# Optimization experiments

Measured on AMD Instinct MI355X. Metric: run time of the kernel, lower is better.

The kernel has to match this reference:

```python
import jax, jax.numpy as jnp
from jax import lax
import numpy as np

D_MODEL = 1024
BATCH = 8
SEQ = 4096
DEPTH = 2
DEC_BATCH = 4
DEC_SEQ = 8192

HEAD_DIM = 64
N_ATTN_HEADS = 8
ATTN_WIDTH = N_ATTN_HEADS * HEAD_DIM
DILATED_PATTERNS = ((128, 1), (512, 4), (2048, 16))
ROT_DIM = HEAD_DIM // 4
ROPE_THETA = 500000.0
N_DN_HEADS = 4
DN_HEAD_DIM = 128
DN_WIDTH = N_DN_HEADS * DN_HEAD_DIM
CHUNK = 64
CONV_K = 5
D_FF = 2816
IN_WIDTH = 3 * ATTN_WIDTH + 4 * DN_WIDTH + 4 * N_DN_HEADS
MIX_WIDTH = ATTN_WIDTH + DN_WIDTH
N_MOD = 9
EPS = 1e-6


def _rmsnorm(x, w):
    xf = x.astype(jnp.float32)
    y = xf * lax.rsqrt(jnp.mean(xf * xf, axis=-1, keepdims=True) + EPS)
    return (y * w.astype(jnp.float32)).astype(x.dtype)


def _l2norm(x):
    return x * lax.rsqrt(jnp.sum(x * x, axis=-1, keepdims=True) + EPS)


def _partial_rope(x):
    S = x.shape[1]
    half = ROT_DIM // 2
    inv = ROPE_THETA ** (-jnp.arange(half, dtype=jnp.float32) / half)
    ang = jnp.arange(S, dtype=jnp.float32)[:, None] * inv[None, :]
    cos = jnp.cos(ang)[None, :, None, :]
    sin = jnp.sin(ang)[None, :, None, :]
    xr = x[..., :ROT_DIM].astype(jnp.float32)
    x1, x2 = xr[..., :half], xr[..., half:]
    rot = jnp.concatenate([x1 * cos - x2 * sin, x2 * cos + x1 * sin], axis=-1).astype(x.dtype)
    return jnp.concatenate([rot, x[..., ROT_DIM:]], axis=-1)


def _dilated_window_attn(q, k, v, dilation, radius):
    B, S, H, Dh = q.shape
    L = S // dilation
    G = B * dilation

    def to_sub(t):
        return t.reshape(B, L, dilation, H, Dh).transpose(0, 2, 1, 3, 4).reshape(G, L, H, Dh)

    qs, ks, vs = to_sub(q), to_sub(k), to_sub(v)
    nb = -(-L // radius)
    Lp = nb * radius
    qb = jnp.pad(qs, ((0, 0), (0, Lp - L), (0, 0), (0, 0))).reshape(G, nb, radius, H, Dh)

    def kblocks(t):
        tp = jnp.pad(t, ((0, 0), (radius, Lp - L + radius), (0, 0), (0, 0))).reshape(G, nb + 2, radius, H, Dh)
        return jnp.concatenate([tp[:, :-2], tp[:, 1:-1], tp[:, 2:]], axis=2)

    kb, vb = kblocks(ks), kblocks(vs)
    qpos = np.arange(nb)[:, None] * radius + np.arange(radius)[None, :]
    kpos = np.arange(nb)[:, None] * radius - radius + np.arange(3 * radius)[None, :]
    valid = ((kpos[:, None, :] >= 0) & (kpos[:, None, :] < L)
             & (np.abs(qpos[:, :, None] - kpos[:, None, :]) <= radius))

    scores = jnp.einsum('gnqhd,gnkhd->gnhqk', qb, kb).astype(jnp.float32) * (Dh ** -0.5)
    scores = jnp.where(valid[None, :, None], scores, -1e30)
    m = jnp.max(scores, axis=-1, keepdims=True)
    p = jnp.exp(scores - m)
    denom = jnp.sum(p, axis=-1, keepdims=True)
    o = jnp.einsum('gnhqk,gnkhd->gnhqd', p, vb.astype(jnp.float32)) / denom
    lse = (m + jnp.log(denom))[..., 0]

    o = o.transpose(0, 1, 3, 2, 4).reshape(G, Lp, H, Dh)[:, :L]
    o = o.reshape(B, dilation, L, H, Dh).transpose(0, 2, 1, 3, 4).reshape(B, S, H, Dh)
    lse = lse.transpose(0, 1, 3, 2).reshape(G, Lp, H)[:, :L]
    lse = lse.reshape(B, dilation, L, H).transpose(0, 2, 1, 3).reshape(B, S, H)
    return o, lse


def _short_conv(x, w):
    S = x.shape[1]
    pad = CONV_K // 2
    xp = jnp.pad(x, ((0, 0), (pad, pad), (0, 0)))
    y = xp[:, 0:S] * w[0]
    for j in range(1, CONV_K):
        y = y + xp[:, j:j + S] * w[j]
    return jax.nn.silu(y)


def _gated_delta_chunked(q, k, v, g, beta):
    B, S, H, Dk = q.shape
    Dv = v.shape[-1]
    N = S // CHUNK

    def chunks(t):
        return t.reshape(B, N, CHUNK, H, t.shape[-1]).transpose(1, 0, 3, 2, 4)

    qc, kc, vc = chunks(q), chunks(k), chunks(v)
    gc = jnp.cumsum(g.reshape(B, N, CHUNK, H).transpose(1, 0, 3, 2), axis=-1)
    bc = beta.reshape(B, N, CHUNK, H).transpose(1, 0, 3, 2)
    lower = np.tril(np.ones((CHUNK, CHUNK), dtype=bool))
    strict = np.tril(np.ones((CHUNK, CHUNK), dtype=bool), -1)
    decay = jnp.exp(jnp.where(lower, gc[..., :, None] - gc[..., None, :], -jnp.inf))
    kbeta = kc * bc[..., None]
    A = jnp.where(strict, jnp.einsum('nbhid,nbhjd->nbhij', kbeta, kc) * decay, 0.0)
    eye = jnp.eye(CHUNK, dtype=jnp.float32)
    T = lax.linalg.triangular_solve(eye + A, jnp.broadcast_to(eye, A.shape), left_side=True, lower=True)
    u = T @ (vc * bc[..., None])
    w = T @ (kbeta * jnp.exp(gc)[..., None])
    qk = jnp.einsum('nbhid,nbhjd->nbhij', qc, kc) * decay

    def step(state, xs):
        q_i, k_i, u_i, w_i, qk_i, g_i = xs
        v_new = u_i - w_i @ state
        o = (q_i * jnp.exp(g_i)[..., None]) @ state + qk_i @ v_new
        g_last = g_i[..., -1]
        k_dec = k_i * jnp.exp(g_last[..., None] - g_i)[..., None]
        state = state * jnp.exp(g_last)[..., None, None] + jnp.einsum('bhcd,bhce->bhde', k_dec, v_new)
        return state, o

    state0 = jnp.zeros((B, H, Dk, Dv), jnp.float32)
    _, o = lax.scan(step, state0, (qc, kc, u, w, qk, gc))
    return o.transpose(1, 0, 3, 2, 4).reshape(B, S, H, Dv)


def _mixer(h, w_in, conv_w, a_log, dt_bias, dn_norm, w_out):
    B, S, _ = h.shape
    proj = h @ w_in
    aq, ak, av, dn_qkv, z, a, b = jnp.split(
        proj, [ATTN_WIDTH, 2 * ATTN_WIDTH, 3 * ATTN_WIDTH, 3 * ATTN_WIDTH + 3 * DN_WIDTH,
               3 * ATTN_WIDTH + 4 * DN_WIDTH, 3 * ATTN_WIDTH + 4 * DN_WIDTH + 2 * N_DN_HEADS], axis=-1)

    aq = _partial_rope(aq.reshape(B, S, N_ATTN_HEADS, HEAD_DIM))
    ak = _partial_rope(ak.reshape(B, S, N_ATTN_HEADS, HEAD_DIM))
    av = av.reshape(B, S, N_ATTN_HEADS, HEAD_DIM)
    outs, lses = [], []
    for window, dil in DILATED_PATTERNS:
        o_g, lse_g = _dilated_window_attn(aq, ak, av, dil, window // (2 * dil))
        outs.append(o_g)
        lses.append(lse_g)
    wts = jax.nn.softmax(jnp.stack(lses, axis=0), axis=0)
    attn = jnp.sum(wts[..., None] * jnp.stack(outs, axis=0), axis=0)
    attn = attn.reshape(B, S, ATTN_WIDTH).astype(h.dtype)

    qkv = _short_conv(dn_qkv, conv_w).astype(jnp.float32)
    dq, dk, dv = jnp.split(qkv, 3, axis=-1)
    dq = _l2norm(dq.reshape(B, S, N_DN_HEADS, DN_HEAD_DIM)) * (DN_HEAD_DIM ** -0.5)
    dk = _l2norm(dk.reshape(B, S, N_DN_HEADS, DN_HEAD_DIM))
    dv = dv.reshape(B, S, N_DN_HEADS, DN_HEAD_DIM)
    a = a.astype(jnp.float32).reshape(B, S, 2, N_DN_HEADS)
    g = -jnp.exp(a_log.astype(jnp.float32)) * jax.nn.softplus(a + dt_bias.astype(jnp.float32))
    beta = jax.nn.sigmoid(b.astype(jnp.float32).reshape(B, S, 2, N_DN_HEADS))
    o_f = _gated_delta_chunked(dq, dk, dv, g[:, :, 0], beta[:, :, 0])
    flip = lambda t: jnp.flip(t, axis=1)
    o_b = flip(_gated_delta_chunked(flip(dq), flip(dk), flip(dv), flip(g[:, :, 1]), flip(beta[:, :, 1])))
    o = o_f + o_b
    zf = z.astype(jnp.float32).reshape(B, S, N_DN_HEADS, DN_HEAD_DIM)
    o = o * lax.rsqrt(jnp.mean(o * o, axis=-1, keepdims=True) + EPS) * dn_norm.astype(jnp.float32) * jax.nn.silu(zf)
    dn = o.reshape(B, S, DN_WIDTH).astype(h.dtype)

    return jnp.concatenate([attn, dn], axis=-1) @ w_out


def _swiglu(h, w_gate, w_up, w_down):
    return (jax.nn.silu(h @ w_gate) * (h @ w_up)) @ w_down


def _trunk(x, c, ada_w, ada_b, norm_ffn1, ffn1_w_gate, ffn1_w_up, ffn1_w_down, norm_mix, w_in, conv_w,
           a_log, dt_bias, dn_norm, w_out, norm_ffn2, ffn2_w_gate, ffn2_w_up, ffn2_w_down, norm_final):
    sc = jax.nn.silu(c)
    for l in range(DEPTH):
        mod = (sc @ ada_w[l] + ada_b[l])[:, None, :]
        sh1, sc1, gt1, sh2, sc2, gt2, sh3, sc3, gt3 = jnp.split(mod, N_MOD, axis=-1)
        h = _rmsnorm(x, norm_ffn1[l]) * (1 + sc1) + sh1
        x = x + 0.5 * gt1 * _swiglu(h, ffn1_w_gate[l], ffn1_w_up[l], ffn1_w_down[l])
        h = _rmsnorm(x, norm_mix[l]) * (1 + sc2) + sh2
        x = x + gt2 * _mixer(h, w_in[l], conv_w[l], a_log[l], dt_bias[l], dn_norm[l], w_out[l])
        h = _rmsnorm(x, norm_ffn2[l]) * (1 + sc3) + sh3
        x = x + 0.5 * gt3 * _swiglu(h, ffn2_w_gate[l], ffn2_w_up[l], ffn2_w_down[l])
    return _rmsnorm(x, norm_final)


def setup_inputs(seed: int = 0) -> dict:
    key = jax.random.key(seed)
    ks = jax.random.split(key, 24)
    f32 = jnp.float32
    D, F = D_MODEL, D_FF
    nrm = lambda k, shape, scale: jax.random.normal(k, shape, f32) * scale
    gain = lambda k, shape: 1.0 + 0.02 * jax.random.normal(k, shape, f32)
    dt = jnp.exp(jax.random.uniform(ks[13], (DEPTH, 2, N_DN_HEADS), f32, np.log(1e-3), np.log(1e-1)))
    return {
        "x_prompt": nrm(ks[0], (BATCH, SEQ, D), 1.0),
        "x_sample": nrm(ks[1], (DEC_BATCH, DEC_SEQ, D), 1.0),
        "c_prompt": nrm(ks[2], (BATCH, D), 1.0),
        "c_sample": nrm(ks[3], (DEC_BATCH, D), 1.0),
        "ada_w": nrm(ks[4], (DEPTH, D, N_MOD * D), D ** -0.5),
        "ada_b": nrm(ks[5], (DEPTH, N_MOD * D), 0.02),
        "norm_ffn1": gain(ks[6], (DEPTH, D)),
        "ffn1_w_gate": nrm(ks[7], (DEPTH, D, F), D ** -0.5),
        "ffn1_w_up": nrm(ks[8], (DEPTH, D, F), D ** -0.5),
        "ffn1_w_down": nrm(ks[9], (DEPTH, F, D), F ** -0.5),
        "norm_mix": gain(ks[10], (DEPTH, D)),
        "w_in": nrm(ks[11], (DEPTH, D, IN_WIDTH), D ** -0.5),
        "conv_w": nrm(ks[12], (DEPTH, CONV_K, 3 * DN_WIDTH), CONV_K ** -0.5),
        "a_log": jnp.log(jax.random.uniform(ks[14], (DEPTH, 2, N_DN_HEADS), f32, 1.0, 16.0)),
        "dt_bias": dt + jnp.log(-jnp.expm1(-dt)),
        "dn_norm": gain(ks[15], (DEPTH, DN_HEAD_DIM)),
        "w_out": nrm(ks[16], (DEPTH, MIX_WIDTH, D), MIX_WIDTH ** -0.5),
        "norm_ffn2": gain(ks[17], (DEPTH, D)),
        "ffn2_w_gate": nrm(ks[18], (DEPTH, D, F), D ** -0.5),
        "ffn2_w_up": nrm(ks[19], (DEPTH, D, F), D ** -0.5),
        "ffn2_w_down": nrm(ks[20], (DEPTH, F, D), F ** -0.5),
        "norm_final": gain(ks[21], (D,)),
    }


def reference(x_prompt, x_sample, c_prompt, c_sample, ada_w, ada_b, norm_ffn1, ffn1_w_gate, ffn1_w_up,
              ffn1_w_down, norm_mix, w_in, conv_w, a_log, dt_bias, dn_norm, w_out, norm_ffn2, ffn2_w_gate,
              ffn2_w_up, ffn2_w_down, norm_final):
    y_prompt = _trunk(x_prompt, c_prompt, ada_w, ada_b, norm_ffn1, ffn1_w_gate, ffn1_w_up, ffn1_w_down,
                      norm_mix, w_in, conv_w, a_log, dt_bias, dn_norm, w_out, norm_ffn2, ffn2_w_gate,
                      ffn2_w_up, ffn2_w_down, norm_final)
    y_sample = _trunk(x_sample, c_sample, ada_w, ada_b, norm_ffn1, ffn1_w_gate, ffn1_w_up, ffn1_w_down,
                      norm_mix, w_in, conv_w, a_log, dt_bias, dn_norm, w_out, norm_ffn2, ffn2_w_gate,
                      ffn2_w_up, ffn2_w_down, norm_final)
    return (y_prompt, y_sample)
```

## Files before the change

### kernel.hip

```cpp
#include <hip/hip_runtime.h>
#include <hip/hip_cooperative_groups.h>
#include <cstdio>
#include <cstdint>
namespace cg = cooperative_groups;
namespace pg8 {
#define PG8_LAS __attribute__((address_space(3)))
typedef unsigned short bf16_t;
typedef short bf16x8 __attribute__((ext_vector_type(8)));
typedef float f32x4 __attribute__((ext_vector_type(4)));
typedef unsigned u32x4 __attribute__((ext_vector_type(4)));
constexpr int BM = 256, BK = 64, HALF = 128, HTB = HALF * BK * 2  , STAGE_BYTES = 8 * HTB, NXCD = 8, WGM = 8;

__host__ __device__ __forceinline__ int lds_byte(int r, int c) { const int st = (r >> 4) * 2 + (c >> 5), rr = r & 15, cc = c & 31, ob = rr * 64 + cc * 2; return st * 1024 + (ob ^ (((ob >> 9) & 1) << 5)); }
__host__ __device__ __forceinline__ void stage_rc(int b, int& R, int& C) { const int st = b / 1024, sb = b % 1024, swz = sb ^ (((sb >> 9) & 1) << 5); R = (st >> 1) * 16 + swz / 64; C = (st & 1) * 32 + (swz % 64) / 2; }
__host__ __device__ __forceinline__ int perm32(int rho) { const int n = rho >> 4, i = rho & 15; return 8 * (i >> 2) + 4 * n + (i & 3); }

struct Unit { int pm, pn; };
struct Gemm { const bf16_t* A; const bf16_t* Bt; int M, N, K; };

struct StaticOrder {
    int nM, nN, nwg, G, c;
    __host__ __device__ void init(int M, int N, int G_, int c_) { nM = M / BM; nN = N / BM; nwg = nM * nN; G = G_; c = c_; }
    __host__ __device__ bool next(int i, Unit& u) const {
        const long L = (long)i * G + c; if (L >= nwg) return false;
        int wgid = (int)L; { const int q = nwg / NXCD, r = nwg % NXCD, xcd = wgid % NXCD, off = wgid / NXCD; wgid = (xcd < r ? xcd * (q + 1) : r * (q + 1) + (xcd - r) * q) + off; }
        const int nig = WGM * nN, gid = wgid / nig, fm = gid * WGM, gsz = (nM - fm) < WGM ? (nM - fm) : WGM;
        u.pm = fm + ((wgid % nig) % gsz); u.pn = (wgid % nig) / gsz; return true;
    }
    __device__ __forceinline__ void a_ready(const Unit&) const {}
    __device__ __forceinline__ void done(const Unit&) const {}
};
typedef __bf16 bf16x2_t __attribute__((ext_vector_type(2)));
typedef float f32x2_t __attribute__((ext_vector_type(2)));
__device__ __forceinline__ unsigned cvt_pk_bf16(float lo, float hi) { unsigned r; asm volatile("v_cvt_pk_bf16_f32 %0, %1, %2" : "=v"(r) : "v"(lo), "v"(hi)); return r; }
__device__ __forceinline__ unsigned cvt_pk_bf16_cv(float lo, float hi) { const f32x2_t v = {lo, hi}; const bf16x2_t b = __builtin_convertvector(v, bf16x2_t); return __builtin_bit_cast(unsigned, b); }
__device__ __forceinline__ int otid() { int t = threadIdx.x; asm volatile("" : "+v"(t)); return t; }
__device__ __forceinline__ float silu_f(float v) { return v * __builtin_amdgcn_rcpf(1.0f + __expf(-v)); }

#define EPI_PIN(p) asm volatile("" : "+v"(p))
struct EpiSwiGLU {
    static constexpr bool PERM = true, AFTER_DRAIN = false;
    bf16_t* O; int ldc;
    __device__ __forceinline__ void operator()(const f32x4 (&acc)[2][2][4][2], const Unit& u, int wr, int wc, int fr, int fq) const {
        const int row0 = u.pm * BM + wr * 64 + fr, col0 = u.pn * 128 + wc * 32 + 8 * fq;
        bf16_t* rowp = O + (size_t)row0 * ldc + col0;
#pragma unroll
        for (int ai = 0; ai < 2; ++ai) {
#pragma unroll
            for (int m = 0; m < 4; ++m) {
                const f32x4 g0 = acc[ai][0][m][0], g1 = acc[ai][0][m][1], u0 = acc[ai][1][m][0], u1 = acc[ai][1][m][1];
                u32x4 w;
                w.x = cvt_pk_bf16(silu_f(g0[0]) * u0[0], silu_f(g0[1]) * u0[1]); w.y = cvt_pk_bf16(silu_f(g0[2]) * u0[2], silu_f(g0[3]) * u0[3]);
                w.z = cvt_pk_bf16(silu_f(g1[0]) * u1[0], silu_f(g1[1]) * u1[1]); w.w = cvt_pk_bf16(silu_f(g1[2]) * u1[2], silu_f(g1[3]) * u1[3]);
                *(u32x4*)rowp = w;
                rowp += (size_t)16 * ldc; EPI_PIN(rowp);
            }
            rowp += (size_t)64 * ldc; EPI_PIN(rowp);
        }
    }
};
struct EpiResid {
    static constexpr bool PERM = false, AFTER_DRAIN = false;
    const float* xin; float* xout; const float* gate; float scale; int half;
    __device__ __forceinline__ void operator()(const f32x4 (&acc)[2][2][4][2], const Unit& u, int wr, int wc, int fr, int fq) const {
        const int row0 = u.pm * BM + wr * 64 + fr, col0 = u.pn * BM + wc * 32 + 4 * fq;
        const int batch = half ? 8 + (u.pm >> 5) : (u.pm >> 4);
        const float* gp = gate + (size_t)batch * 9216 + col0;
        f32x4 gv[2][2];
#pragma unroll
        for (int bj = 0; bj < 2; ++bj)
#pragma unroll
            for (int n = 0; n < 2; ++n) gv[bj][n] = *(const f32x4*)(gp + bj * HALF + n * 16) * scale;
        const float* xp = xin + (size_t)row0 * 1024 + col0; float* op = xout + (size_t)row0 * 1024 + col0;
#pragma unroll
        for (int ai = 0; ai < 2; ++ai) {
#pragma unroll
            for (int m = 0; m < 4; ++m) {
#pragma unroll
                for (int bj = 0; bj < 2; ++bj)
#pragma unroll
                    for (int n = 0; n < 2; ++n) { const f32x4 xi = *(const f32x4*)(xp + bj * HALF + n * 16); *(f32x4*)(op + bj * HALF + n * 16) = xi + gv[bj][n] * acc[ai][bj][m][n]; }
                xp += 16 * 1024; op += 16 * 1024; EPI_PIN(xp); EPI_PIN(op);
                asm volatile("" ::: "memory"); }
            xp += 64 * 1024; op += 64 * 1024; EPI_PIN(xp); EPI_PIN(op);
        }
    }
};
struct EpiProj {
    static constexpr bool PERM = true, AFTER_DRAIN = false;
    static constexpr size_t OFF_PA = (size_t)144 << 20, OFF_PD = (size_t)272 << 20, OFF_Z = (size_t)240 << 20;
    unsigned char* wsb; float* AB; const float* rope; int smask;
    __device__ __forceinline__ void operator()(const f32x4 (&acc)[2][2][4][2], const Unit& u, int wr, int wc, int fr, int fq) const {
        const int row0 = u.pm * BM + wr * 64 + fr, pn = u.pn;
        if (pn < 14) {
            const size_t poff = pn < 6 ? OFF_PA : (pn < 12 ? OFF_PD : OFF_Z); bf16_t* P = (bf16_t*)(wsb + poff); const int ldp = pn < 12 ? 1536 : 512;
            const int col0 = (pn < 6 ? pn : (pn < 12 ? pn - 6 : pn - 12)) * 256 + wc * 32 + 8 * fq;
            const bool rot = (pn < 4) && ((wc & 1) == 0) && (fq < 2);
            const float sgn = (fq & 1) ? 1.f : -1.f;
            bf16_t* rowp = P + (size_t)row0 * ldp + col0; int row = row0;
#pragma unroll
            for (int ai = 0; ai < 2; ++ai) {
#pragma unroll
                for (int m = 0; m < 4; ++m) {
                    f32x4 c0 = {0.f, 0.f, 0.f, 0.f}, c1 = c0, s0 = c0, s1 = c0;
                    if (pn < 4) { const float* rp = rope + (size_t)(row & smask) * 16; c0 = *(const f32x4*)rp; c1 = *(const f32x4*)(rp + 4); s0 = *(const f32x4*)(rp + 8); s1 = *(const f32x4*)(rp + 12); }
#pragma unroll
                    for (int bj = 0; bj < 2; ++bj) { f32x4 v0 = acc[ai][bj][m][0], v1 = acc[ai][bj][m][1];
                        if (pn < 4) { f32x4 p0, p1;
#pragma unroll
                            for (int j = 0; j < 4; ++j) { p0[j] = __shfl_xor(v0[j], 16); p1[j] = __shfl_xor(v1[j], 16); }
                            const f32x4 r0 = v0 * c0 + sgn * (p0 * s0), r1 = v1 * c1 + sgn * (p1 * s1);
                            if (rot) { v0 = r0; v1 = r1; } }
                        u32x4 w; w.x = cvt_pk_bf16(v0[0], v0[1]); w.y = cvt_pk_bf16(v0[2], v0[3]); w.z = cvt_pk_bf16(v1[0], v1[1]); w.w = cvt_pk_bf16(v1[2], v1[3]);
                        *(u32x4*)(rowp + bj * HALF) = w; }
                    rowp += (size_t)16 * ldp; row += 16; EPI_PIN(rowp); EPI_PIN(row);
                    asm volatile("" ::: "memory"); }
                rowp += (size_t)64 * ldp; row += 64; EPI_PIN(rowp); EPI_PIN(row);
            }
        } else {
            if (wc == 0 && fq < 2) {
                float* ap = AB + (size_t)row0 * 16 + 8 * fq;
#pragma unroll
                for (int ai = 0; ai < 2; ++ai) {
#pragma unroll
                    for (int m = 0; m < 4; ++m) { *(f32x4*)ap = acc[ai][0][m][0]; *(f32x4*)(ap + 4) = acc[ai][0][m][1]; ap += 16 * 16; EPI_PIN(ap); }
                    ap += 64 * 16; EPI_PIN(ap); }
            }
        }
    }
};

template <class Epi, class Sched, bool ALIGN_EPI = false, bool SP2 = false>
__device__ __forceinline__ void gemm_phase(PG8_LAS unsigned char* lds, const Gemm g, const Sched& S, const Epi& E) {
    const int tid = otid(), wid = __builtin_amdgcn_readfirstlane(tid >> 6), lane = tid & 63, wr = wid >> 2, wc = wid & 3, fr = lane & 15, fq = lane >> 4;
    const int K = g.K, nt = K / BK;
    unsigned voffA[2], voffB[2];
#pragma unroll
    for (int i = 0; i < 2; ++i) { int R, C; stage_rc(tid * 16 + i * 8192, R, C); const int Rb = Epi::PERM ? ((R & ~31) + perm32(R & 31)) : R;
        voffA[i] = (unsigned)(R * K + C) * 2u; voffB[i] = (unsigned)(Rb * K + C) * 2u; }
    const size_t kstep = (size_t)(BK * 2);
    const size_t hstep = (size_t)HALF * K * 2;
    const size_t tstep = 2 * hstep;
    const unsigned ldsw = (unsigned)wid * 1024u;
    const int aoff = lds_byte(wr * 64 + fr, fq * 8), boff = lds_byte(wc * 32 + fr, fq * 8);
#define PG8_SA(b, h) (((b) * 2 + (h)) * HTB)
#define PG8_SB(b, h) ((4 + (b) * 2 + (h)) * HTB)
#define PG8_STAGE(bufoff, gbase, voff) do { _Pragma("unroll") for (int _i = 0; _i < 2; ++_i) \
        __builtin_amdgcn_global_load_lds((const unsigned*)((const char*)(gbase) + (voff)[_i]), (PG8_LAS unsigned*)(lds + (bufoff) + ldsw + _i * 8192), 16, 0, 0); } while (0)
#define PG8_LDA(dst, b, h) do { _Pragma("unroll") for (int m = 0; m < 4; ++m) _Pragma("unroll") for (int k = 0; k < 2; ++k) dst[m][k] = *(const PG8_LAS bf16x8*)(lds + PG8_SA(b, h) + aoff + m * 2048 + k * 1024); } while (0)
#define PG8_LDB(dst, b, h) do { _Pragma("unroll") for (int n = 0; n < 2; ++n) _Pragma("unroll") for (int k = 0; k < 2; ++k) dst[n][k] = *(const PG8_LAS bf16x8*)(lds + PG8_SB(b, h) + boff + n * 2048 + k * 1024); } while (0)
#define PG8_MMA(ai, bj, At, Bt) do { __builtin_amdgcn_s_setprio(1); _Pragma("unroll") for (int m = 0; m < 4; ++m) _Pragma("unroll") for (int n = 0; n < 2; ++n) _Pragma("unroll") for (int k = 0; k < 2; ++k) \
        acc[ai][bj][m][n] = __builtin_amdgcn_mfma_f32_16x16x32_bf16(Bt[n][k], At[m][k], acc[ai][bj][m][n], 0, 0, 0); __builtin_amdgcn_s_setprio(0); } while (0)
#define PG8_WAIT_V(n) asm volatile("s_waitcnt vmcnt(" #n ")" ::: "memory")
#define PG8_WAIT_L(n) asm volatile("s_waitcnt lgkmcnt(" #n ")" ::: "memory")
#define PG8_BAR __builtin_amdgcn_s_barrier()
#define PG8_SCHED __builtin_amdgcn_sched_barrier(0)
    Unit cur, nxt; int ui = 0;
    if (!S.next(0, cur)) return;
    f32x4 acc[2][2][4][2];
#pragma unroll
    for (int a = 0; a < 2; ++a)
#pragma unroll
        for (int b = 0; b < 2; ++b)
// ... 63 lines not shown
            for (int b = 0; b < 2; ++b)
#pragma unroll
                for (int m = 0; m < 4; ++m)
#pragma unroll
                    for (int n = 0; n < 2; ++n) acc[a][b][m][n] = (f32x4){0.f, 0.f, 0.f, 0.f};
        cur = nxt; cA = nA; cB = nB; ++ui;
        if constexpr (ALIGN_EPI) { if (wr == 1) PG8_BAR; }
    }
    PG8_WAIT_V(0);
    if constexpr (!ALIGN_EPI) { if (wr == 0) PG8_BAR; }
    PG8_BAR;
    if constexpr (Epi::AFTER_DRAIN) { E.fused(acc, cur, wr, wc, fr, fq, lds, wid, lane); S.done(cur); }
#undef PG8_SA
#undef PG8_SB
#undef PG8_STAGE
#undef PG8_LDA
#undef PG8_LDB
#undef PG8_MMA
#undef PG8_WAIT_V
#undef PG8_WAIT_L
#undef PG8_BAR
#undef PG8_SCHED
}
}

#define LAS __attribute__((address_space(3)))
typedef unsigned short bf16;
typedef short bf16x8 __attribute__((ext_vector_type(8)));
typedef short s16x4 __attribute__((ext_vector_type(4)));
typedef float f32x4 __attribute__((ext_vector_type(4)));
typedef unsigned v4u __attribute__((ext_vector_type(4)));
typedef unsigned v2u __attribute__((ext_vector_type(2)));
#define MFMA16(a, b, c) __builtin_amdgcn_mfma_f32_16x16x32_bf16((a), (b), (c), 0, 0, 0)
#define CAT8(lo, hi) __builtin_shufflevector((lo), (hi), 0, 1, 2, 3, 4, 5, 6, 7)
#define LDS_WAIT() asm volatile("s_waitcnt lgkmcnt(0)" ::: "memory")

constexpr int D = 1024, FF = 2816, MH = 32768, NPROJ = 3840, INW = 3600;
constexpr float EPS = 1e-6f;
constexpr size_t MiB = 1u << 20;
constexpr size_t WS_MOD = 1 * MiB, WS_ROPE = 2 * MiB;
constexpr size_t WS_WGU1 = 4 * MiB, WS_WD1 = 15 * MiB, WS_WIN = 15 * MiB + 5632 * 1024, WS_WOUT = 28 * MiB, WS_WGU2 = 30 * MiB, WS_WD2 = 41 * MiB;
constexpr size_t WS_H = 48 * MiB, WS_DQ = 48 * MiB, WS_DK = 80 * MiB, WS_DV = 112 * MiB, WS_OF = 80 * MiB, WS_OB = 112 * MiB;
constexpr size_t WS_ACT = 112 * MiB, WS_PA = 144 * MiB, WS_Z = 240 * MiB, WS_CH = 272 * MiB, WS_PD = 272 * MiB, WS_OG = 272 * MiB, WS_LSE = 368 * MiB, WS_MIX = 374 * MiB;
constexpr size_t WS_AB = 496 * MiB, WS_GB = 498 * MiB, WS_GC = 500 * MiB, WS_END = 501 * MiB;
constexpr int LDS_BYTES = 163840;
constexpr int CHJOB = 57344;

__device__ __forceinline__ float bf2f(unsigned short v) { return __uint_as_float(((unsigned)v) << 16); }
__device__ __forceinline__ float bflo(unsigned w) { return __uint_as_float(w << 16); }
__device__ __forceinline__ float bfhi(unsigned w) { return __uint_as_float(w & 0xffff0000u); }
__device__ __forceinline__ unsigned pk2(float lo, float hi) { return pg8::cvt_pk_bf16(lo, hi); }
__device__ __forceinline__ float opaque_one() { float o = 1.0f; asm volatile("" : "+v"(o)); return o; }
__device__ __forceinline__ float silu(float v) { return v * __builtin_amdgcn_rcpf(1.0f + __expf(-v)); }
__device__ __forceinline__ float wave_sum(float v) {
#pragma unroll
    for (int o = 1; o < 64; o <<= 1) v += __shfl_xor(v, o);
    return v;
}
__device__ __forceinline__ bf16x8 pack8(const f32x4 a, const f32x4 b) {
    v4u w; w.x = pk2(a[0], a[1]); w.y = pk2(a[2], a[3]); w.z = pk2(b[0], b[1]); w.w = pk2(b[2], b[3]);
    return __builtin_bit_cast(bf16x8, w);
}
__device__ __forceinline__ bf16x8 pack8cv(const f32x4 a, const f32x4 b) {
    v4u w; w.x = pg8::cvt_pk_bf16_cv(a[0], a[1]); w.y = pg8::cvt_pk_bf16_cv(a[2], a[3]); w.z = pg8::cvt_pk_bf16_cv(b[0], b[1]); w.w = pg8::cvt_pk_bf16_cv(b[2], b[3]);
    return __builtin_bit_cast(bf16x8, w);
}
__device__ __forceinline__ f32x4 ld_bf4(const bf16* p) { const v2u w = *(const v2u*)p; return (f32x4){bflo(w.x), bfhi(w.x), bflo(w.y), bfhi(w.y)}; }

__device__ __forceinline__ void ph_mod(const float* c_prompt, const float* c_sample, const float* ada_w, const float* ada_b, float* MOD, LAS unsigned char* lds) {
    const int tid = pg8::otid(), lane = tid & 63, wave = tid >> 6;
    LAS float* sc = (LAS float*)lds;
    LAS float* red = (LAS float*)(lds + 49152);
    for (int i = tid; i < 12 * 1024; i += 512) { const int b = i >> 10, k = i & 1023; const float v = b < 8 ? c_prompt[b * 1024 + k] : c_sample[(b - 8) * 1024 + k]; sc[i] = silu(v); }
    __syncthreads();
    const int cl = tid & 7, kg = tid >> 3;
    for (int item = blockIdx.x; item < 576; item += gridDim.x) {
        const int layer = item / 288, cg32 = item % 288, col = cg32 * 32 + cl * 4;
        float acc[12][4];
#pragma unroll
        for (int b = 0; b < 12; ++b)
#pragma unroll
            for (int j = 0; j < 4; ++j) acc[b][j] = 0.f;
        const float* wp = ada_w + (size_t)layer * 1024 * 9216 + col;
#pragma unroll 4
        for (int kk = 0; kk < 16; ++kk) { const int k = kg * 16 + kk; const f32x4 w = *(const f32x4*)(wp + (size_t)k * 9216);
#pragma unroll
            for (int b = 0; b < 12; ++b) { const float s = sc[b * 1024 + k];
#pragma unroll
                for (int j = 0; j < 4; ++j) acc[b][j] += s * w[j]; } }
#pragma unroll
        for (int b = 0; b < 12; ++b)
#pragma unroll
            for (int j = 0; j < 4; ++j) { float v = acc[b][j]; v += __shfl_xor(v, 8); v += __shfl_xor(v, 16); v += __shfl_xor(v, 32); if ((lane >> 3) == 0) red[(wave * 8 + cl) * 48 + b * 4 + j] = v; }
        __syncthreads();
        if (tid < 384) { const int b = tid >> 5, c = tid & 31; float s = 0.f;
#pragma unroll
            for (int w = 0; w < 8; ++w) s += red[(w * 8 + (c >> 2)) * 48 + b * 4 + (c & 3)];
            MOD[(size_t)(layer * 12 + b) * 9216 + cg32 * 32 + c] = s + ada_b[layer * 9216 + cg32 * 32 + c]; }
        __syncthreads();
    }
}
__device__ __forceinline__ void ph_rope(float* ROPE) {
    for (int idx = blockIdx.x * 512 + pg8::otid(); idx < 8192 * 8; idx += gridDim.x * 512) {
        const int s = idx >> 3, i = idx & 7;
        const float inv = exp2f(-(float)i * 0.125f * 18.931568569324174f);
        const float ang = (float)s * inv;
// ... 73 lines not shown
        const float rstd = __builtin_amdgcn_rsqf(wave_sum(s) * (1.f / D) + EPS);
#pragma unroll
        for (int j = 0; j < 4; ++j) xr[64 * j] = v[j] * rstd * A[j];
    }
}
__device__ __forceinline__ void ph_dnpre(const bf16* PD, const float* AB, const float* conv_w, const float* a_log, const float* dt_bias,
                                         bf16* DQ, bf16* DK, bf16* DV, float* GB, int S) {
    const int tid_ = pg8::otid(), lane = tid_ & 63, wave = tid_ >> 6;
    const int gw = blockIdx.x * 8 + wave, NGW = gridDim.x * 8;
    for (int t0 = gw * 16; t0 < MH; t0 += NGW * 16) {
        const int s0 = t0 & (S - 1);
        for (int part = 0; part < 3; ++part) {
            const bf16* src = PD + part * 512 + lane * 8;
            bf16* dst = (part == 0 ? DQ : (part == 1 ? DK : DV)) + lane * 8;
            f32x4 w[5][2];
#pragma unroll
            for (int j = 0; j < 5; ++j) { const float* wp = conv_w + j * 1536 + part * 512 + lane * 8; w[j][0] = *(const f32x4*)wp; w[j][1] = *(const f32x4*)(wp + 4); }
            v4u r0, r1, r2, r3, r4;
            const v4u zero = {0u, 0u, 0u, 0u};
#define ROWLD(off) (((unsigned)(s0 + (off)) < (unsigned)S) ? *(const v4u*)(src + (size_t)(t0 + (off)) * 1536) : zero)
            r0 = ROWLD(-2); r1 = ROWLD(-1); r2 = ROWLD(0); r3 = ROWLD(1);
            for (int i = 0; i < 16; ++i) {
                r4 = ROWLD(i + 2);
                f32x4 y0, y1;
#define TAP(rr, j, first) { const f32x4 a = {bflo(rr.x), bfhi(rr.x), bflo(rr.y), bfhi(rr.y)}, b = {bflo(rr.z), bfhi(rr.z), bflo(rr.w), bfhi(rr.w)}; \
                    if (first) { y0 = a * w[j][0]; y1 = b * w[j][1]; } else { y0 += a * w[j][0]; y1 += b * w[j][1]; } }
                TAP(r0, 0, true) TAP(r1, 1, false) TAP(r2, 2, false) TAP(r3, 3, false) TAP(r4, 4, false)
#undef TAP
#pragma unroll
                for (int e = 0; e < 4; ++e) { y0[e] = silu(y0[e]); y1[e] = silu(y1[e]); }
                if (part < 2) {
                    float ss = (y0.x * y0.x + y0.y * y0.y) + (y0.z * y0.z + y0.w * y0.w) + (y1.x * y1.x + y1.y * y1.y) + (y1.z * y1.z + y1.w * y1.w);
                    ss += __shfl_xor(ss, 1); ss += __shfl_xor(ss, 2); ss += __shfl_xor(ss, 4); ss += __shfl_xor(ss, 8);
                    const float scl = __builtin_amdgcn_rsqf(ss + EPS) * (part == 0 ? 0.08838834764831845f : 1.0f);
                    y0 *= scl; y1 *= scl;
                }
                v4u o; o.x = pk2(y0.x, y0.y); o.y = pk2(y0.z, y0.w); o.z = pk2(y1.x, y1.y); o.w = pk2(y1.z, y1.w);
                *(v4u*)(dst + (size_t)(t0 + i) * 512) = o;
                r0 = r1; r1 = r2; r2 = r3; r3 = r4;
            }
#undef ROWLD
        }
#pragma unroll
        for (int jj = 0; jj < 4; ++jj) { const int idx = lane + 64 * jj, tok = t0 + (idx >> 4), c = idx & 15; const float v = AB[(size_t)tok * 16 + c];
            float res;
            if (c < 8) { const float xx = v + dt_bias[c]; const float sp = fmaxf(xx, 0.f) + __logf(1.0f + __expf(-fabsf(xx))); res = -__expf(a_log[c]) * sp; }
            else res = __builtin_amdgcn_rcpf(1.0f + __expf(-v));
            GB[(size_t)tok * 16 + c] = res; }
    }
}
__device__ __forceinline__ void ph_attn(const bf16* P, bf16* OG, float* LSE, int S, int lgS, LAS unsigned char* lds) {
    const int tid = pg8::otid(), lane = tid & 63, wave = tid >> 6, l15 = lane & 15, g = lane >> 4;
    const float one = opaque_one();
    LAS unsigned char* KL = lds; LAS unsigned char* VT = lds + 41472;
    for (int u = blockIdx.x; u < 3 * 8 * 256; u += gridDim.x) {
        const int tb = u & 255, h = (u >> 8) & 7, p = u >> 11;
        const int lgd = 2 * p, L = S >> lgd, nb = L >> 7, bps = S >> 7;
        const int seq = tb >> (lgS - 7), lb = tb & (bps - 1);
        const int r = lb / nb, ib = lb - r * nb, i0 = ib << 7;
        const int seqbase = seq << lgS;
        __syncthreads();
        for (int idx = tid; idx < 288 * 8; idx += 512) {
            const int kl = idx >> 3, pc = idx & 7, ik = i0 - 64 + kl;
            v4u kv = {0u, 0u, 0u, 0u}, vv = kv;
            if (ik >= 0 && ik < L) { const bf16* src = P + (size_t)(seqbase + (ik << lgd) + r) * 1536 + h * 64 + pc * 8; kv = *(const v4u*)(src + 512); vv = *(const v4u*)(src + 1024); }
            *(LAS v4u*)(KL + kl * 144 + pc * 16) = kv;
#pragma unroll
            for (int e = 0; e < 8; ++e) { const unsigned wv = vv[e >> 1]; *(LAS unsigned short*)(VT + (pc * 8 + e) * 592 + kl * 2) = (unsigned short)((e & 1) ? (wv >> 16) : (wv & 0xffffu)); }
        }
        __syncthreads();
        const int iq = i0 + 16 * wave + l15, tokq = seqbase + (iq << lgd) + r;
        bf16x8 qf[2];
#pragma unroll
        for (int ks = 0; ks < 2; ++ks) qf[ks] = *(const bf16x8*)(P + (size_t)tokq * 1536 + h * 64 + 32 * ks + 8 * g);
        f32x4 acc[4];
#pragma unroll
        for (int dt = 0; dt < 4; ++dt) acc[dt] = (f32x4){0.f, 0.f, 0.f, 0.f};
        float m = -1e30f, lsum = 0.f;
        for (int s = 0; s < 5; ++s) {
            const int kl0 = 16 * wave + 32 * s;
            f32x4 c[2];
#pragma unroll
            for (int t = 0; t < 2; ++t) { c[t] = (f32x4){0.f, 0.f, 0.f, 0.f};
#pragma unroll
                for (int ks = 0; ks < 2; ++ks) { const bf16x8 a = *(const LAS bf16x8*)(KL + (kl0 + 16 * t + l15) * 144 + (32 * ks + 8 * g) * 2); c[t] = MFMA16(a, qf[ks], c[t]); } }
            float sc[8]; float mx = -1e30f;
#pragma unroll
            for (int t = 0; t < 2; ++t)
#pragma unroll
                for (int rg = 0; rg < 4; ++rg) { const int ik = i0 - 64 + kl0 + 16 * t + 4 * g + rg, dl = ik - iq;
                    const bool valid = (ik >= 0) && (ik < L) && (dl <= 64) && (dl >= -64);
                    const float sv = valid ? c[t][rg] * 0.18033688011112042f : -1e30f; sc[t * 4 + rg] = sv; mx = fmaxf(mx, sv); }
            mx = fmaxf(mx, __shfl_xor(mx, 16)); mx = fmaxf(mx, __shfl_xor(mx, 32));
            const float mn = fmaxf(m, mx), alpha = __builtin_amdgcn_exp2f(m - mn); m = mn;
            float ps = 0.f; f32x4 p0, p1;
#pragma unroll
            for (int e = 0; e < 4; ++e) { p0[e] = __builtin_amdgcn_exp2f(sc[e] - mn); p1[e] = __builtin_amdgcn_exp2f(sc[4 + e] - mn); ps += p0[e] + p1[e]; }
            lsum = lsum * alpha + ps;
            const bf16x8 pf = pack8(p0 * one, p1 * one);
#pragma unroll
            for (int dt = 0; dt < 4; ++dt) { acc[dt] *= alpha;
                const s16x4 lo = *(const LAS s16x4*)(VT + (16 * dt + l15) * 592 + (kl0 + 4 * g) * 2), hi = *(const LAS s16x4*)(VT + (16 * dt + l15) * 592 + (kl0 + 16 + 4 * g) * 2);
                acc[dt] = MFMA16(CAT8(lo, hi), pf, acc[dt]); }
        }
        lsum += __shfl_xor(lsum, 16); lsum += __shfl_xor(lsum, 32);
        const float inv = 1.0f / lsum;
        bf16* og = OG + ((size_t)p * MH + tokq) * 512 + h * 64 + 4 * g;
#pragma unroll
        for (int dt = 0; dt < 4; ++dt) { v2u w; w.x = pk2(acc[dt][0] * inv, acc[dt][1] * inv); w.y = pk2(acc[dt][2] * inv, acc[dt][3] * inv); *(v2u*)(og + 16 * dt) = w; }
        if (g == 0) LSE[((size_t)p * MH + tokq) * 8 + h] = (m + __log2f(lsum)) * 0.6931471805599453f;
    }
}
__device__ __forceinline__ void ph_chunk(const bf16* DQ, const bf16* DK, const bf16* DV, const float* GB, unsigned char* CH, float* GC, int S, int lgS, LAS unsigned char* lds) {
    const int tid_ = pg8::otid(), lane = tid_ & 63, wave = tid_ >> 6, l15 = lane & 15, g = lane >> 4;
    const float one = opaque_one();
    LAS unsigned char* wl = lds + wave * 18432;
    LAS float* Al = (LAS float*)wl; LAS float* gcs = (LAS float*)(wl + 17408); LAS float* bts = gcs + 64;
    LAS bf16* TP = (LAS bf16*)wl; LAS bf16* TPP = (LAS bf16*)(wl + 8192);
    for (int job = blockIdx.x * 8 + wave; job < 4096; job += gridDim.x * 8) {
        const int dir = job & 1, h = (job >> 1) & 3, cgi = job >> 3, cps = S >> 6;
        const int seq = cgi >> (lgS - 6), n = cgi & (cps - 1), seqbase = seq << lgS;
#define TOK(c) (seqbase + (dir ? (S - 1 - (64 * n + (c))) : (64 * n + (c))))
        {   const int tokc = TOK(lane);
            const float gv = GB[(size_t)tokc * 16 + dir * 4 + h], bv = GB[(size_t)tokc * 16 + 8 + dir * 4 + h];
            float cs = gv;
#pragma unroll
            for (int o = 1; o < 64; o <<= 1) { const float t = __shfl_up(cs, o); if (lane >= o) cs += t; }
            gcs[lane] = cs; bts[lane] = bv; GC[(size_t)job * 64 + lane] = cs; }
        LDS_WAIT();
        bf16x8 kf[4][4];
#pragma unroll
        for (int t = 0; t < 4; ++t)
#pragma unroll
            for (int ks = 0; ks < 4; ++ks) kf[t][ks] = *(const bf16x8*)(DK + (size_t)TOK(16 * t + l15) * 512 + h * 128 + 32 * ks + 8 * g);
#pragma unroll
        for (int it = 0; it < 4; ++it) { const int i = 16 * it + l15; const float gi = gcs[i], bi = bts[i];
#pragma unroll
            for (int jt = 0; jt <= it; ++jt) { f32x4 c = {0.f, 0.f, 0.f, 0.f};
#pragma unroll
                for (int ks = 0; ks < 4; ++ks) c = MFMA16(kf[jt][ks], kf[it][ks], c);
                const f32x4 gj = *(const LAS f32x4*)(gcs + 16 * jt + 4 * g); f32x4 o;
#pragma unroll
                for (int rg = 0; rg < 4; ++rg) { const int j = 16 * jt + 4 * g + rg; o[rg] = (j < i) ? bi * c[rg] * __expf(gi - gj[rg]) : 0.f; }
                *(LAS f32x4*)(Al + i * 68 + 16 * jt + 4 * g) = o; } }
        unsigned char* chb = CH + (size_t)job * CHJOB;
        bf16* UT = (bf16*)chb; bf16* Wm = (bf16*)(chb + 16384); bf16* KT = (bf16*)(chb + 32768); bf16* QK = (bf16*)(chb + 49152);
#pragma unroll
        for (int it = 0; it < 4; ++it) { const int i = 16 * it + l15; const float gi = gcs[i];
            bf16x8 qfr[4];
#pragma unroll
            for (int ks = 0; ks < 4; ++ks) qfr[ks] = *(const bf16x8*)(DQ + (size_t)TOK(i) * 512 + h * 128 + 32 * ks + 8 * g);
#pragma unroll
            for (int jt = 0; jt < 4; ++jt) { v2u out = {0u, 0u};
                if (jt <= it) { f32x4 c = {0.f, 0.f, 0.f, 0.f};
#pragma unroll
                    for (int ks = 0; ks < 4; ++ks) c = MFMA16(kf[jt][ks], qfr[ks], c);
                    const f32x4 gj = *(const LAS f32x4*)(gcs + 16 * jt + 4 * g); f32x4 o;
#pragma unroll
                    for (int rg = 0; rg < 4; ++rg) { const int j = 16 * jt + 4 * g + rg; o[rg] = (j <= i) ? c[rg] * __expf(gi - gj[rg]) : 0.f; }
                    out.x = pk2(o[0], o[1]); out.y = pk2(o[2], o[3]); }
                *(v2u*)(QK + i * 64 + 16 * jt + 4 * g) = out; } }
        LDS_WAIT();
        float t[64];
#pragma unroll
// ... 392 lines not shown
```

Baseline: 9.056 ms.

## Prefetch next attention tile into registers, repack LDS layout, use permlane swaps

The dilated attention phase now loads the next work unit's K/V into registers while the current unit computes. It also permutes the V-transpose LDS layout so each wave reads a full bf16x8 fragment in one load, and hoists the K/V LDS reads ahead of the MFMAs. Cross-lane max/sum reductions and the RoPE partner exchange switch from shfl_xor to permlane16/32 swaps. The residual epilogue gets a four-deep register prefetch of the input rows. The cost is higher register pressure, and the reworked kl0 indexing and LDS permutation carry correctness risk.

```diff
diff --git a/kernel.hip b/kernel.hip
--- a/kernel.hip
+++ b/kernel.hip
@@ -71,19 +71,22 @@
         for (int bj = 0; bj < 2; ++bj)
 #pragma unroll
             for (int n = 0; n < 2; ++n) gv[bj][n] = *(const f32x4*)(gp + bj * HALF + n * 16) * scale;
-        const float* xp = xin + (size_t)row0 * 1024 + col0; float* op = xout + (size_t)row0 * 1024 + col0;
-#pragma unroll
-        for (int ai = 0; ai < 2; ++ai) {
-#pragma unroll
-            for (int m = 0; m < 4; ++m) {
-#pragma unroll
-                for (int bj = 0; bj < 2; ++bj)
-#pragma unroll
-                    for (int n = 0; n < 2; ++n) { const f32x4 xi = *(const f32x4*)(xp + bj * HALF + n * 16); *(f32x4*)(op + bj * HALF + n * 16) = xi + gv[bj][n] * acc[ai][bj][m][n]; }
-                xp += 16 * 1024; op += 16 * 1024; EPI_PIN(xp); EPI_PIN(op);
-                asm volatile("" ::: "memory"); }
-            xp += 64 * 1024; op += 64 * 1024; EPI_PIN(xp); EPI_PIN(op);
-        }
+        const float* lp = xin + (size_t)row0 * 1024 + col0; float* op = xout + (size_t)row0 * 1024 + col0;
+        f32x4 xb[4][2][2];
+#define EPI_LD(slot) do { _Pragma("unroll") for (int bj = 0; bj < 2; ++bj) _Pragma("unroll") for (int n = 0; n < 2; ++n) xb[slot][bj][n] = *(const f32x4*)(lp + bj * HALF + n * 16); } while (0)
+#define EPI_LADV(grp) do { lp += (((grp) & 3) == 3 ? 80 : 16) * 1024; EPI_PIN(lp); } while (0)
+        EPI_LD(0); EPI_LADV(0); EPI_LD(1); EPI_LADV(1); EPI_LD(2); EPI_LADV(2); EPI_LD(3); EPI_LADV(3);
+#pragma unroll
+        for (int grp = 0; grp < 8; ++grp) { const int ai = grp >> 2, m = grp & 3, slot = grp & 3;
+#pragma unroll
+            for (int bj = 0; bj < 2; ++bj)
+#pragma unroll
+                for (int n = 0; n < 2; ++n) *(f32x4*)(op + bj * HALF + n * 16) = xb[slot][bj][n] + gv[bj][n] * acc[ai][bj][m][n];
+            op += (m == 3 ? 80 : 16) * 1024; EPI_PIN(op);
+            if (grp + 4 < 8) { EPI_LD(slot); EPI_LADV(grp + 4); }
+        }
+#undef EPI_LD
+#undef EPI_LADV
     }
 };
 struct EpiProj {
@@ -108,7 +111,9 @@
                     for (int bj = 0; bj < 2; ++bj) { f32x4 v0 = acc[ai][bj][m][0], v1 = acc[ai][bj][m][1];
                         if (pn < 4) { f32x4 p0, p1;
 #pragma unroll
-                            for (int j = 0; j < 4; ++j) { p0[j] = __shfl_xor(v0[j], 16); p1[j] = __shfl_xor(v1[j], 16); }
+                            for (int j = 0; j < 4; ++j) {
+                                const auto s0 = __builtin_amdgcn_permlane16_swap(__float_as_uint(v0[j]), __float_as_uint(v0[j]), false, false), s1 = __builtin_amdgcn_permlane16_swap(__float_as_uint(v1[j]), __float_as_uint(v1[j]), false, false);
+                                p0[j] = __uint_as_float((fq & 1) ? s0[0] : s0[1]); p1[j] = __uint_as_float((fq & 1) ? s1[0] : s1[1]); }
                             const f32x4 r0 = v0 * c0 + sgn * (p0 * s0), r1 = v1 * c1 + sgn * (p1 * s1);
                             if (rot) { v0 = r0; v1 = r1; } }
                         u32x4 w; w.x = cvt_pk_bf16(v0[0], v0[1]); w.y = cvt_pk_bf16(v0[2], v0[3]); w.z = cvt_pk_bf16(v1[0], v1[1]); w.w = cvt_pk_bf16(v1[2], v1[3]);
@@ -278,6 +283,10 @@
 __device__ __forceinline__ unsigned pk2(float lo, float hi) { return pg8::cvt_pk_bf16(lo, hi); }
 __device__ __forceinline__ float opaque_one() { float o = 1.0f; asm volatile("" : "+v"(o)); return o; }
 __device__ __forceinline__ float silu(float v) { return v * __builtin_amdgcn_rcpf(1.0f + __expf(-v)); }
+__device__ __forceinline__ float xmax16(float x) { auto r = __builtin_amdgcn_permlane16_swap(__float_as_uint(x), __float_as_uint(x), false, false); return fmaxf(__uint_as_float(r[0]), __uint_as_float(r[1])); }
+__device__ __forceinline__ float xmax32(float x) { auto r = __builtin_amdgcn_permlane32_swap(__float_as_uint(x), __float_as_uint(x), false, false); return fmaxf(__uint_as_float(r[0]), __uint_as_float(r[1])); }
+__device__ __forceinline__ float xsum16(float x) { auto r = __builtin_amdgcn_permlane16_swap(__float_as_uint(x), __float_as_uint(x), false, false); return __uint_as_float(r[0]) + __uint_as_float(r[1]); }
+__device__ __forceinline__ float xsum32(float x) { auto r = __builtin_amdgcn_permlane32_swap(__float_as_uint(x), __float_as_uint(x), false, false); return __uint_as_float(r[0]) + __uint_as_float(r[1]); }
 __device__ __forceinline__ float wave_sum(float v) {
 #pragma unroll
     for (int o = 1; o < 64; o <<= 1) v += __shfl_xor(v, o);
@@ -457,22 +466,24 @@
 __device__ __forceinline__ void ph_attn(const bf16* P, bf16* OG, float* LSE, int S, int lgS, LAS unsigned char* lds) {
     const int tid = pg8::otid(), lane = tid & 63, wave = tid >> 6, l15 = lane & 15, g = lane >> 4;
     const float one = opaque_one();
-    LAS unsigned char* KL = lds; LAS unsigned char* VT = lds + 41472;
+    LAS unsigned char* KL = lds; LAS unsigned char* VT = lds + 46080;
+    v4u kvr[5], vvr[5];
+#define AT_DECODE(u_) const int tb = (u_) & 255, h = ((u_) >> 8) & 7, p = (u_) >> 11; const int lgd = 2 * p, L = S >> lgd, nb = L >> 7, bps = S >> 7; \
+        const int seq = tb >> (lgS - 7), lb = tb & (bps - 1); const int r = lb / nb, ib = lb - r * nb, i0 = ib << 7; const int seqbase = seq << lgS;
+#define AT_LOAD(u_) do { AT_DECODE(u_) _Pragma("unroll") for (int j = 0; j < 5; ++j) { const int idx = tid + 512 * j; const int kl = idx >> 3, pc = idx & 7, ik = i0 - 64 + kl; \
+            kvr[j] = (v4u){0u, 0u, 0u, 0u}; vvr[j] = kvr[j]; \
+            if (idx < 288 * 8 && ik >= 0 && ik < L) { const bf16* src = P + (size_t)(seqbase + (ik << lgd) + r) * 1536 + h * 64 + pc * 8; kvr[j] = *(const v4u*)(src + 512); vvr[j] = *(const v4u*)(src + 1024); } } } while (0)
+    if ((int)blockIdx.x < 3 * 8 * 256) AT_LOAD((int)blockIdx.x);
     for (int u = blockIdx.x; u < 3 * 8 * 256; u += gridDim.x) {
-        const int tb = u & 255, h = (u >> 8) & 7, p = u >> 11;
-        const int lgd = 2 * p, L = S >> lgd, nb = L >> 7, bps = S >> 7;
-        const int seq = tb >> (lgS - 7), lb = tb & (bps - 1);
-        const int r = lb / nb, ib = lb - r * nb, i0 = ib << 7;
-        const int seqbase = seq << lgS;
+        AT_DECODE(u)
         __syncthreads();
-        for (int idx = tid; idx < 288 * 8; idx += 512) {
-            const int kl = idx >> 3, pc = idx & 7, ik = i0 - 64 + kl;
-            v4u kv = {0u, 0u, 0u, 0u}, vv = kv;
-            if (ik >= 0 && ik < L) { const bf16* src = P + (size_t)(seqbase + (ik << lgd) + r) * 1536 + h * 64 + pc * 8; kv = *(const v4u*)(src + 512); vv = *(const v4u*)(src + 1024); }
-            *(LAS v4u*)(KL + kl * 144 + pc * 16) = kv;
-#pragma unroll
-            for (int e = 0; e < 8; ++e) { const unsigned wv = vv[e >> 1]; *(LAS unsigned short*)(VT + (pc * 8 + e) * 592 + kl * 2) = (unsigned short)((e & 1) ? (wv >> 16) : (wv & 0xffffu)); }
-        }
+#pragma unroll
+        for (int j = 0; j < 5; ++j) { const int idx = tid + 512 * j; const int kl = idx >> 3, pc = idx & 7;
+            const int k5 = kl & 31, klp = (kl & ~31) + ((k5 & 16) ? (8 * ((k5 - 16) >> 2) + 4 + (k5 & 3)) : (8 * (k5 >> 2) + (k5 & 3)));
+            if (idx < 288 * 8) { *(LAS v4u*)(KL + kl * 160 + pc * 16) = kvr[j];
+#pragma unroll
+                for (int e = 0; e < 8; ++e) { const unsigned wv = vvr[j][e >> 1]; *(LAS unsigned short*)(VT + (pc * 8 + e) * 608 + klp * 2) = (unsigned short)((e & 1) ? (wv >> 16) : (wv & 0xffffu)); } } }
+        if (u + (int)gridDim.x < 3 * 8 * 256) AT_LOAD(u + (int)gridDim.x);
         __syncthreads();
         const int iq = i0 + 16 * wave + l15, tokq = seqbase + (iq << lgd) + r;
         bf16x8 qf[2];
@@ -483,12 +494,20 @@
         for (int dt = 0; dt < 4; ++dt) acc[dt] = (f32x4){0.f, 0.f, 0.f, 0.f};
         float m = -1e30f, lsum = 0.f;
         for (int s = 0; s < 5; ++s) {
-            const int kl0 = 16 * wave + 32 * s;
+            const int kl0 = 32 * (wave >> 1) + 32 * s;
+            bf16x8 ka[2][2], vfr[4];
+#pragma unroll
+            for (int t = 0; t < 2; ++t)
+#pragma unroll
+                for (int ks = 0; ks < 2; ++ks) ka[t][ks] = *(const LAS bf16x8*)(KL + (kl0 + 16 * t + l15) * 160 + (32 * ks + 8 * g) * 2);
+#pragma unroll
+            for (int dt = 0; dt < 4; ++dt) vfr[dt] = *(const LAS bf16x8*)(VT + (16 * dt + l15) * 608 + kl0 * 2 + 16 * g);
+            __builtin_amdgcn_sched_barrier(0);
             f32x4 c[2];
 #pragma unroll
             for (int t = 0; t < 2; ++t) { c[t] = (f32x4){0.f, 0.f, 0.f, 0.f};
 #pragma unroll
-                for (int ks = 0; ks < 2; ++ks) { const bf16x8 a = *(const LAS bf16x8*)(KL + (kl0 + 16 * t + l15) * 144 + (32 * ks + 8 * g) * 2); c[t] = MFMA16(a, qf[ks], c[t]); } }
+                for (int ks = 0; ks < 2; ++ks) c[t] = MFMA16(ka[t][ks], qf[ks], c[t]); }
             float sc[8]; float mx = -1e30f;
 #pragma unroll
             for (int t = 0; t < 2; ++t)
@@ -496,7 +515,7 @@
                 for (int rg = 0; rg < 4; ++rg) { const int ik = i0 - 64 + kl0 + 16 * t + 4 * g + rg, dl = ik - iq;
                     const bool valid = (ik >= 0) && (ik < L) && (dl <= 64) && (dl >= -64);
                     const float sv = valid ? c[t][rg] * 0.18033688011112042f : -1e30f; sc[t * 4 + rg] = sv; mx = fmaxf(mx, sv); }
-            mx = fmaxf(mx, __shfl_xor(mx, 16)); mx = fmaxf(mx, __shfl_xor(mx, 32));
+            mx = xmax32(xmax16(mx));
             const float mn = fmaxf(m, mx), alpha = __builtin_amdgcn_exp2f(m - mn); m = mn;
             float ps = 0.f; f32x4 p0, p1;
 #pragma unroll
@@ -505,16 +524,17 @@
             const bf16x8 pf = pack8(p0 * one, p1 * one);
 #pragma unroll
             for (int dt = 0; dt < 4; ++dt) { acc[dt] *= alpha;
-                const s16x4 lo = *(const LAS s16x4*)(VT + (16 * dt + l15) * 592 + (kl0 + 4 * g) * 2), hi = *(const LAS s16x4*)(VT + (16 * dt + l15) * 592 + (kl0 + 16 + 4 * g) * 2);
-                acc[dt] = MFMA16(CAT8(lo, hi), pf, acc[dt]); }
-        }
-        lsum += __shfl_xor(lsum, 16); lsum += __shfl_xor(lsum, 32);
+                acc[dt] = MFMA16(vfr[dt], pf, acc[dt]); }
+        }
+        lsum = xsum32(xsum16(lsum));
         const float inv = 1.0f / lsum;
         bf16* og = OG + ((size_t)p * MH + tokq) * 512 + h * 64 + 4 * g;
 #pragma unroll
         for (int dt = 0; dt < 4; ++dt) { v2u w; w.x = pk2(acc[dt][0] * inv, acc[dt][1] * inv); w.y = pk2(acc[dt][2] * inv, acc[dt][3] * inv); *(v2u*)(og + 16 * dt) = w; }
         if (g == 0) LSE[((size_t)p * MH + tokq) * 8 + h] = (m + __log2f(lsum)) * 0.6931471805599453f;
     }
+#undef AT_LOAD
+#undef AT_DECODE
 }
 __device__ __forceinline__ void ph_chunk(const bf16* DQ, const bf16* DK, const bf16* DV, const float* GB, unsigned char* CH, float* GC, int S, int lgS, LAS unsigned char* lds) {
     const int tid_ = pg8::otid(), lane = tid_ & 63, wave = tid_ >> 6, l15 = lane & 15, g = lane >> 4;
```

After: 9.050 ms. No clear change (-0.1%).
